# Performance work log

Measured on AMD Instinct MI355X. Metric: run time of the kernel, lower is better.

## Reference

```python
"""Hybrid decoder trunk: parallel head groups (Hymba-style) of a chunked gated-DeltaNet linear attention
and a causal multi-scale pooling mixer sharing one combined input projection and one output projection,
followed by a gated MLP with a causal depthwise convolution (ConvFFN), pre-RMSNorm, plain residual adds
and one final RMSNorm.

Inputs:  x (BATCH, SEQ, D_MODEL) float32, per-layer parameters stacked over a leading DEPTH axis.
Output:  (BATCH, SEQ, D_MODEL).
"""
import math
import jax, jax.numpy as jnp
from jax import lax

D_MODEL = 2048
BATCH = 4
SEQ = 2048
DEPTH = 1

MIX_WIDTH = D_MODEL
DN_WIDTH = MIX_WIDTH // 2
DN_HEAD_DIM = 128
DN_HEADS = DN_WIDTH // DN_HEAD_DIM
POOL_WIDTH = MIX_WIDTH - DN_WIDTH
POOL_WINDOWS = (2, 4, 8, 16)
POOL_GROUPS = len(POOL_WINDOWS)
POOL_GROUP_DIM = POOL_WIDTH // POOL_GROUPS
SHORT_CONV = 4
CHUNK = 64
D_FF = 5632
FFN_CONV = 3
EPS = 1e-6
IN_WIDTH = 4 * DN_WIDTH + 2 * DN_HEADS + POOL_WIDTH


def rms_norm(x, w):
    xf = x.astype(jnp.float32)
    y = xf * lax.rsqrt(jnp.mean(xf * xf, axis=-1, keepdims=True) + EPS)
    return (y * w.astype(jnp.float32)).astype(x.dtype)


def l2norm(x):
    return x * lax.rsqrt(jnp.sum(x * x, axis=-1, keepdims=True) + EPS)


def causal_dwconv(x, w, b=None):
    K = w.shape[0]
    S = x.shape[1]
    xp = jnp.pad(x, ((0, 0), (K - 1, 0), (0, 0)))
    y = w[0] * xp[:, :S]
    for j in range(1, K):
        y = y + w[j] * xp[:, j:j + S]
    if b is not None:
        y = y + b
    return y


def chunk_gated_delta_rule(q, k, v, beta, g):
    """Gated delta rule S_t = exp(g_t)(I - b_t k_t k_t^T) S_{t-1} + b_t k_t v_t^T, o_t = S_t^T q_t.
    q,k (B,H,S,dk) l2-normalised, v (B,H,S,dv), beta,g (B,H,S); all float32. Returns (B,H,S,dv)."""
    B, H, S, dk = q.shape
    dv = v.shape[-1]
    n = S // CHUNK
    q = q * (dk ** -0.5)
    rs = lambda t: t.reshape(B, H, n, CHUNK, *t.shape[3:])
    q, k, v, beta, g = rs(q), rs(k), rs(v), rs(beta), rs(g)
    g = jnp.cumsum(g, axis=-1)
    k_beta = k * beta[..., None]
    v_beta = v * beta[..., None]
    idx = jnp.arange(CHUNK)
    causal = idx[:, None] >= idx[None, :]
    strict = idx[:, None] > idx[None, :]
    decay = jnp.exp(jnp.where(causal, g[..., :, None] - g[..., None, :], -jnp.inf))
    L = jnp.where(strict, jnp.einsum('bhncd,bhnmd->bhncm', k_beta, k) * decay, 0.0)
    eye = jnp.eye(CHUNK, dtype=q.dtype)
    rhs = jnp.concatenate([v_beta, k_beta * jnp.exp(g)[..., None]], axis=-1)
    sol = lax.linalg.triangular_solve(L + eye, rhs, left_side=True, lower=True, unit_diagonal=True)
    value, k_cum = sol[..., :dv], sol[..., dv:]
    qk = jnp.einsum('bhncd,bhnmd->bhncm', q, k) * decay
    q_g = q * jnp.exp(g)[..., None]
    k_tail = k * jnp.exp(g[..., -1:] - g)[..., None]
    g_last = jnp.exp(g[..., -1])
    xs = tuple(jnp.moveaxis(t, 2, 0) for t in (qk, q_g, k_tail, value, k_cum, g_last))

    def step(state, inp):
        qk_c, qg_c, kt_c, v_c, kc_c, gl_c = inp
        v_new = v_c - jnp.einsum('bhcd,bhde->bhce', kc_c, state)
        o = jnp.einsum('bhcd,bhde->bhce', qg_c, state) + jnp.einsum('bhcm,bhme->bhce', qk_c, v_new)
        state = state * gl_c[..., None, None] + jnp.einsum('bhcd,bhce->bhde', kt_c, v_new)
        return state, o

    state0 = jnp.zeros((B, H, dk, dv), dtype=q.dtype)
    _, o = lax.scan(step, state0, xs)
    return jnp.moveaxis(o, 0, 2).reshape(B, H, S, dv)


def multiscale_pool(u, pool_w, pool_scale):
    """Causal PoolFormer token mixer: per channel group, trailing-window mean (window 2/4/8/16,
    cumulative-sum form, count excludes padding) minus the token, per-group linear map, per-channel scale."""
    B, S, _ = u.shape
    uf = u.astype(jnp.float32).reshape(B, S, POOL_GROUPS, POOL_GROUP_DIM)
    csum = jnp.cumsum(uf, axis=1)
    pos = jnp.arange(1, S + 1, dtype=jnp.float32)[None, :, None]
    pooled = []
    for gi, w in enumerate(POOL_WINDOWS):
        c = csum[:, :, gi]
        prev = jnp.pad(c, ((0, 0), (w, 0), (0, 0)))[:, :S]
        pooled.append((c - prev) / jnp.minimum(pos, float(w)) - uf[:, :, gi])
    d = jnp.stack(pooled, axis=2)
    y = jnp.einsum('bsgc,gcd->bsgd', d, pool_w.astype(jnp.float32)).reshape(B, S, POOL_WIDTH)
    return (y * pool_scale.astype(jnp.float32)).astype(u.dtype)


def hybrid_layer(x, norm1_w, w_in, conv_qkv_w, a_log, dt_bias, out_norm_w, pool_w, pool_scale,
                 w_out, norm2_w, w_up, conv_ffn_w, conv_ffn_b, w_down):
    B, S, _ = x.shape
    f32 = jnp.float32
    h = rms_norm(x, norm1_w)
    proj = h @ w_in
    cuts = [3 * DN_WIDTH, 4 * DN_WIDTH, 4 * DN_WIDTH + DN_HEADS, 4 * DN_WIDTH + 2 * DN_HEADS]
    qkv, z, beta_logit, a_logit, u = jnp.split(proj, cuts, axis=-1)
    qkv = jax.nn.silu(causal_dwconv(qkv, conv_qkv_w))
    q, k, v = jnp.split(qkv, 3, axis=-1)
    to_heads = lambda t: t.reshape(B, S, DN_HEADS, DN_HEAD_DIM).transpose(0, 2, 1, 3).astype(f32)
    q = l2norm(to_heads(q))
    k = l2norm(to_heads(k))
    v = to_heads(v)
    beta = jax.nn.sigmoid(beta_logit.astype(f32)).transpose(0, 2, 1)
    g = (-jnp.exp(a_log.astype(f32)) *
         jax.nn.softplus(a_logit.astype(f32) + dt_bias.astype(f32))).transpose(0, 2, 1)
    o = chunk_gated_delta_rule(q, k, v, beta, g).transpose(0, 2, 1, 3)
    o = rms_norm(o, out_norm_w) * jax.nn.silu(z.reshape(B, S, DN_HEADS, DN_HEAD_DIM).astype(f32))
    o_dn = o.reshape(B, S, DN_WIDTH).astype(x.dtype)
    o_pool = multiscale_pool(u, pool_w, pool_scale)
    x = x + jnp.concatenate([o_dn, o_pool], axis=-1) @ w_out
    h = rms_norm(x, norm2_w)
    up = causal_dwconv(h @ w_up, conv_ffn_w, conv_ffn_b)
    gate, val = jnp.split(up, 2, axis=-1)
    x = x + (jax.nn.silu(gate) * val) @ w_down
    return x


def setup_inputs(seed: int = 0) -> dict:
    key = jax.random.key(seed)
    ks = jax.random.split(key, 17)
    nrm = lambda k, shape, s: jax.random.normal(k, shape, dtype=jnp.float32) * s
    L = DEPTH
    dt = jnp.exp(jax.random.uniform(ks[5], (L, DN_HEADS), minval=math.log(1e-3), maxval=math.log(0.1)))
    return {
        "x": nrm(ks[0], (BATCH, SEQ, D_MODEL), 1.0),
        "norm1_w": 1.0 + nrm(ks[1], (L, D_MODEL), 0.02),
        "w_in": nrm(ks[2], (L, D_MODEL, IN_WIDTH), D_MODEL ** -0.5),
        "conv_qkv_w": nrm(ks[3], (L, SHORT_CONV, 3 * DN_WIDTH), SHORT_CONV ** -0.5),
        "a_log": jnp.log(jax.random.uniform(ks[4], (L, DN_HEADS), minval=1.0, maxval=16.0)),
        "dt_bias": dt + jnp.log(-jnp.expm1(-dt)),
        "out_norm_w": 1.0 + nrm(ks[6], (L, DN_HEAD_DIM), 0.02),
        "pool_w": nrm(ks[7], (L, POOL_GROUPS, POOL_GROUP_DIM, POOL_GROUP_DIM), POOL_GROUP_DIM ** -0.5),
        "pool_scale": 1.0 + nrm(ks[8], (L, POOL_WIDTH), 0.02),
        "w_out": nrm(ks[9], (L, MIX_WIDTH, D_MODEL), MIX_WIDTH ** -0.5),
        "norm2_w": 1.0 + nrm(ks[10], (L, D_MODEL), 0.02),
        "w_up": nrm(ks[11], (L, D_MODEL, 2 * D_FF), D_MODEL ** -0.5),
        "conv_ffn_w": nrm(ks[12], (L, FFN_CONV, 2 * D_FF), FFN_CONV ** -0.5),
        "conv_ffn_b": nrm(ks[13], (L, 2 * D_FF), 0.01),
        "w_down": nrm(ks[14], (L, D_FF, D_MODEL), D_FF ** -0.5),
        "final_norm_w": 1.0 + nrm(ks[15], (D_MODEL,), 0.02),
    }


def reference(x, norm1_w, w_in, conv_qkv_w, a_log, dt_bias, out_norm_w, pool_w, pool_scale,
              w_out, norm2_w, w_up, conv_ffn_w, conv_ffn_b, w_down, final_norm_w):
    for l in range(DEPTH):
        x = hybrid_layer(x, norm1_w[l], w_in[l], conv_qkv_w[l], a_log[l], dt_bias[l], out_norm_w[l],
                         pool_w[l], pool_scale[l], w_out[l], norm2_w[l], w_up[l], conv_ffn_w[l],
                         conv_ffn_b[l], w_down[l])
    return rms_norm(x, final_norm_w)
```

## Files before the change

kernel.hip:

```cpp
#include <hip/hip_runtime.h>
#include <hip/hip_cooperative_groups.h>
#include <cstdio>
#include <cstdint>
namespace cg = cooperative_groups;

#ifndef ONE_LAUNCH
#define ONE_LAUNCH 1
#endif

#ifndef PLIST
#define PLIST 0,1,2,3,4,5,6,7,8
#endif
#define LAS __attribute__((address_space(3)))
typedef unsigned short bf16_t;
typedef short bf16x8 __attribute__((ext_vector_type(8)));
typedef float f32x4 __attribute__((ext_vector_type(4)));
typedef float f32x2 __attribute__((ext_vector_type(2)));
typedef float f32x16 __attribute__((ext_vector_type(16)));
typedef unsigned u32x4 __attribute__((ext_vector_type(4)));
typedef unsigned u32x2 __attribute__((ext_vector_type(2)));
typedef __bf16 bf16x2_t __attribute__((ext_vector_type(2)));

__device__ __forceinline__ unsigned pk2(float lo, float hi) { f32x2 v = {lo, hi}; bf16x2_t r = __builtin_convertvector(v, bf16x2_t); return __builtin_bit_cast(unsigned, r); }
__device__ __forceinline__ float bflo(unsigned w) { return __uint_as_float(w << 16); }
// ... 199 lines not shown
#undef PG8_LDB
#undef PG8_MMA
#undef PG8_WAIT_V
#undef PG8_WAIT_L
#undef PG8_BAR
#undef PG8_SCHED
}
}

struct EpiProj {
    static constexpr bool PERM = true;
    bf16_t* P; float* logits; const float* rstd;
    __device__ __forceinline__ void operator()(const f32x4 (&acc)[2][2][4][2], const pg8::Unit& u, int wr, int wc, int fr, int fq) const {
        const int row0 = u.pm * 256 + wr * 64 + fr;
        if (u.pn < 20) {
            const int col0 = u.pn * 256 + wc * 32 + 8 * fq;
#pragma unroll
            for (int ai = 0; ai < 2; ++ai)
#pragma unroll
                for (int m = 0; m < 4; ++m) { const int row = row0 + ai * 128 + m * 16; const float rs = rstd[row]; bf16_t* rowp = P + (size_t)row * NPROJ + col0;
#pragma unroll
                    for (int bj = 0; bj < 2; ++bj) { const f32x4 v0 = acc[ai][bj][m][0] * rs, v1 = acc[ai][bj][m][1] * rs;
                        u32x4 w; w.x = pk2(v0[0], v0[1]); w.y = pk2(v0[2], v0[3]); w.z = pk2(v1[0], v1[1]); w.w = pk2(v1[2], v1[3]);
                        *(u32x4*)(rowp + bj * 128) = w; } }
        } else if (wc == 0 && fq < 2) {
#pragma unroll
            for (int ai = 0; ai < 2; ++ai)
#pragma unroll
                for (int m = 0; m < 4; ++m) { const int row = row0 + ai * 128 + m * 16; const float rs = rstd[row]; float* lp = logits + (size_t)row * 16 + 8 * fq;
                    *(f32x4*)lp = acc[ai][0][m][0] * rs; *(f32x4*)(lp + 4) = acc[ai][0][m][1] * rs; }
        }
    }
};
struct EpiBf {
    static constexpr bool PERM = true;
    bf16_t* O; int ldc; int colbase; const float* ssq;
    __device__ __forceinline__ void operator()(const f32x4 (&acc)[2][2][4][2], const pg8::Unit& u, int wr, int wc, int fr, int fq) const {
        const int row0 = u.pm * 256 + wr * 64 + fr; const int col0 = colbase + u.pn * 256 + wc * 32 + 8 * fq;
#pragma unroll
        for (int ai = 0; ai < 2; ++ai)
#pragma unroll
            for (int m = 0; m < 4; ++m) { const int row = row0 + ai * 128 + m * 16; const float rs = ssq ? rsqrtf(ssq[row] * (1.0f / DM) + EPS) : 1.0f; bf16_t* rowp = O + (size_t)row * ldc + col0;
#pragma unroll
                for (int bj = 0; bj < 2; ++bj) { const f32x4 v0 = acc[ai][bj][m][0] * rs, v1 = acc[ai][bj][m][1] * rs;
                    u32x4 w; w.x = pk2(v0[0], v0[1]); w.y = pk2(v0[2], v0[3]); w.z = pk2(v1[0], v1[1]); w.w = pk2(v1[2], v1[3]);
                    *(u32x4*)(rowp + bj * 128) = w; } }
    }
};
struct EpiRes {
    static constexpr bool PERM = false;
    const float* base; float* out; bf16_t* ob; float* ssq;
    __device__ __forceinline__ void operator()(const f32x4 (&acc)[2][2][4][2], const pg8::Unit& u, int wr, int wc, int fr, int fq) const {
        const int row0 = u.pm * 256 + wr * 64 + fr, col0 = u.pn * 256 + wc * 32 + 4 * fq;
#pragma unroll
        for (int ai = 0; ai < 2; ++ai)
#pragma unroll
            for (int m = 0; m < 4; ++m) { const int row = row0 + ai * 128 + m * 16; const size_t off = (size_t)row * DM + col0; float ss = 0.f;
#pragma unroll
                for (int bj = 0; bj < 2; ++bj)
#pragma unroll
                    for (int n = 0; n < 2; ++n) { const f32x4 b = *(const f32x4*)(base + off + bj * 128 + n * 16); const f32x4 v = b + acc[ai][bj][m][n];
                        *(f32x4*)(out + off + bj * 128 + n * 16) = v; ss += (v[0] * v[0] + v[1] * v[1]) + (v[2] * v[2] + v[3] * v[3]);
                        if (ob) { u32x2 w; w.x = pk2(v[0], v[1]); w.y = pk2(v[2], v[3]); *(u32x2*)(ob + off + bj * 128 + n * 16) = w; } }
                ss += __shfl_xor(ss, 16); ss += __shfl_xor(ss, 32);
                if (fq == 0) atomicAdd(ssq + row, ss);
                asm volatile("" ::: "memory"); }
    }
};

struct Params { const float* in[16]; float* out; unsigned char* ws; int ph_lo, ph_hi; };
enum { I_X = 0, I_N1W, I_WIN, I_CONVQ, I_ALOG, I_DTB, I_ONW, I_POOLW, I_POOLS, I_WOUT, I_N2W, I_WUP, I_CONVF, I_CONVFB, I_WDOWN, I_FNW };

__device__ __forceinline__ void tr_item(const float* W, int ldw, int col0, int nvalid, bf16_t* WT, int ldk, int row0, int k0, const float* kscale, const float* nscale, LAS float* scr, int lane) {
    const int n = lane & 31;
#pragma unroll 8
    for (int i = 0; i < 32; ++i) { const int kk = 2 * i + (lane >> 5); float v = (n < nvalid) ? W[(size_t)(k0 + kk) * ldw + col0 + n] : 0.f; if (kscale) v *= kscale[k0 + kk]; scr[kk * 33 + n] = v; }
    asm volatile("s_waitcnt lgkmcnt(0)" ::: "memory");
    const int c = lane & 7;
#pragma unroll
    for (int j = 0; j < 4; ++j) { const int nn = (lane >> 3) + 8 * j; const LAS float* s = scr + (8 * c) * 33 + nn; const float sc = nscale ? nscale[nn] : 1.0f;
        u32x4 o; o.x = pk2(s[0 * 33] * sc, s[1 * 33] * sc); o.y = pk2(s[2 * 33] * sc, s[3 * 33] * sc); o.z = pk2(s[4 * 33] * sc, s[5 * 33] * sc); o.w = pk2(s[6 * 33] * sc, s[7 * 33] * sc);
        *(u32x4*)(WT + (size_t)(row0 + nn) * ldk + k0 + 8 * c) = o; }
    asm volatile("s_waitcnt lgkmcnt(0)" ::: "memory");
}

__device__ __forceinline__ void tr64_item(const float* W, int ldw, int col0, bf16_t* WT, int ldk, int row0, int k0, const float* kscale, const float* nscale, LAS float* scr, int lane) {
    f32x4 v[16];
    const int l15 = lane & 15, lq = lane >> 4;
#pragma unroll
    for (int i = 0; i < 16; ++i) v[i] = *(const f32x4*)(W + (size_t)(k0 + 4 * i + lq) * ldw + col0 + 4 * l15);
    if (kscale) {
#pragma unroll
        for (int i = 0; i < 16; ++i) v[i] = v[i] * kscale[k0 + 4 * i + lq];
    }
#pragma unroll
    for (int i = 0; i < 16; ++i) { LAS float* d = scr + (4 * i + lq) * 65 + 4 * l15; d[0] = v[i][0]; d[1] = v[i][1]; d[2] = v[i][2]; d[3] = v[i][3]; }
    asm volatile("s_waitcnt lgkmcnt(0)" ::: "memory");
    const int c = lane & 7;
#pragma unroll
    for (int j = 0; j < 8; ++j) { const int nn = (lane >> 3) + 8 * j; const LAS float* sp = scr + (8 * c) * 65 + nn; const float sc = nscale ? nscale[nn] : 1.0f;
        u32x4 o; o.x = pk2(sp[0 * 65] * sc, sp[1 * 65] * sc); o.y = pk2(sp[2 * 65] * sc, sp[3 * 65] * sc); o.z = pk2(sp[4 * 65] * sc, sp[5 * 65] * sc); o.w = pk2(sp[6 * 65] * sc, sp[7 * 65] * sc);
        *(u32x4*)(WT + (size_t)(row0 + nn) * ldk + k0 + 8 * c) = o; }
    asm volatile("s_waitcnt lgkmcnt(0)" ::: "memory");
}
__device__ __forceinline__ float wave_sum(float v) {
#pragma unroll
    for (int o = 1; o < 64; o <<= 1) v += __shfl_xor(v, o);
    return v;
}
__device__ __forceinline__ void phase_prep(const Params& p, LAS unsigned char* lds) {
    const int tid = threadIdx.x, lane = tid & 63, wave = tid >> 6;
    const int gw = blockIdx.x * 8 + wave, NGW = gridDim.x * 8;
    unsigned char* ws = p.ws;
    LAS float* scr = (LAS float*)(lds + wave * 16640);
    bf16_t* WinT = (bf16_t*)(ws + OFF_WIN); bf16_t* WoutT = (bf16_t*)(ws + OFF_WOUT); bf16_t* PoolT = (bf16_t*)(ws + OFF_POOLT);
    constexpr int I_A = 32 * 64, I_B = 32 * 16, I_C = 32, I_O = 32 * 32, I_P = 64;
    constexpr int NIT = I_A + I_B + I_C + I_O + I_P;
    for (int it = gw; it < NIT; it += NGW) {
        int r = it;
        if (r < I_A) { const int kb = r / 64, nb = r % 64; tr64_item(p.in[I_WIN], INW, 64 * nb, WinT, DM, 64 * nb, 64 * kb, p.in[I_N1W], nullptr, scr, lane); continue; } r -= I_A;
        if (r < I_B) { const int kb = r / 16, nb = r % 16; tr64_item(p.in[I_WIN], INW, 4112 + 64 * nb, WinT, DM, 4096 + 64 * nb, 64 * kb, p.in[I_N1W], nullptr, scr, lane); continue; } r -= I_B;
        if (r < I_C) { tr_item(p.in[I_WIN], INW, 4096, 16, WinT, DM, 5120, 64 * r, p.in[I_N1W], nullptr, scr, lane); continue; } r -= I_C;
        if (r < I_O) { const int kb = r / 32, nb = r % 32; tr64_item(p.in[I_WOUT], DM, 64 * nb, WoutT, DM, 64 * nb, 64 * kb, nullptr, nullptr, scr, lane); continue; } r -= I_O;
        { const int g = r / 16, kb = (r % 16) / 4, nb = r % 4; tr64_item(p.in[I_POOLW] + (size_t)g * 65536, 256, 64 * nb, PoolT + (size_t)g * 65536, 256, 64 * nb, 64 * kb, nullptr, p.in[I_POOLS] + g * 256 + 64 * nb, scr, lane); }
    }
    { u32x4* z = (u32x4*)(WinT + (size_t)5152 * DM); const int nz = (N1 - 5152) * DM / 8;
      for (int i = blockIdx.x * 512 + tid; i < nz; i += gridDim.x * 512) z[i] = (u32x4){0u, 0u, 0u, 0u}; }
    { float* z = (float*)(ws + OFF_SSQ2); for (int i = blockIdx.x * 512 + tid; i < 2 * MTOK; i += gridDim.x * 512) z[i] = 0.f; }
    bf16_t* XB = (bf16_t*)(ws + OFF_XB); float* rstd1 = (float*)(ws + OFF_RSTD1);
    for (int m = gw; m < MTOK; m += NGW) {
        const f32x4* xr = (const f32x4*)(p.in[I_X] + (size_t)m * DM) + lane; f32x4 v[8]; float s = 0.f;
#pragma unroll
        for (int j = 0; j < 8; ++j) { v[j] = xr[64 * j]; s += (v[j][0] * v[j][0] + v[j][1] * v[j][1]) + (v[j][2] * v[j][2] + v[j][3] * v[j][3]); }
        s = wave_sum(s);
        if (lane == 0) rstd1[m] = rsqrtf(s * (1.0f / DM) + EPS);
        u32x2* o = (u32x2*)(XB + (size_t)m * DM) + lane;
#pragma unroll
        for (int j = 0; j < 8; ++j) { u32x2 w; w.x = pk2(v[j][0], v[j][1]); w.y = pk2(v[j][2], v[j][3]); o[64 * j] = w; }
    }
}


__device__ __forceinline__ void phase_prep2(const Params& p, LAS unsigned char* lds, int vw, int nvw) {
    const int lane = threadIdx.x & 63, wave = threadIdx.x >> 6;
    LAS float* scr = (LAS float*)(lds + wave * 16640);
    bf16_t* WupT = (bf16_t*)(p.ws + OFF_WUP); bf16_t* WdownT = (bf16_t*)(p.ws + OFF_WDOWN);
    constexpr int I_U = 32 * 176, I_D = 88 * 32;
    for (int it = vw; it < I_U + I_D; it += nvw) {
        if (it < I_U) { const int kb = it / 176, nb = it % 176; tr64_item(p.in[I_WUP], NUP, 64 * nb, WupT, DM, 64 * nb, 64 * kb, p.in[I_N2W], nullptr, scr, lane); }
        else { const int r = it - I_U, kb = r / 32, nb = r % 32; tr64_item(p.in[I_WDOWN], DM, 64 * nb, WdownT, DFF, 64 * nb, 64 * kb, nullptr, nullptr, scr, lane); }
    }
}

constexpr int CP_Q = 0, CP_K = 33792, CP_V = 67584, CP_L = 101376, CP_MISC = 118784;
__device__ __forceinline__ void chunk_prep(const Params& p, LAS unsigned char* lds, int item) {
    const int tid = threadIdx.x, lane = tid & 63, wave = tid >> 6;
    const int b = item >> 8, h = (item >> 5) & 7, n = item & 31;
    const int t0 = b * SEQ + n * CH, tl0 = n * CH;
    unsigned char* ws = p.ws;
    const bf16_t* proj = (const bf16_t*)(ws + OFF_PROJ);
    const float* logits = (const float*)(ws + OFF_LOGIT);
    unsigned char* cb = ws + OFF_CHUNK + (size_t)item * CHUNK_BYTES;
    float* value_o = (float*)cb; bf16_t* kcum_o = (bf16_t*)(cb + 32768); bf16_t* qg_o = (bf16_t*)(cb + 49152); bf16_t* ktT_o = (bf16_t*)(cb + 65536); bf16_t* qk_o = (bf16_t*)(cb + 81920);
    LAS float* qS = (LAS float*)(lds + CP_Q); LAS float* kS = (LAS float*)(lds + CP_K); LAS float* vS = (LAS float*)(lds + CP_V); LAS float* Ls = (LAS float*)(lds + CP_L);
    LAS float* betaS = (LAS float*)(lds + CP_MISC); LAS float* gcS = betaS + 64; LAS float* sclk = betaS + 128; LAS float* egS = betaS + 192; LAS float* etS = betaS + 256;
    const float* cw = p.in[I_CONVQ];
    for (int it = tid; it < 3072; it += 512) {
        const int mat = it >> 10, r = (it & 1023) >> 4, c = (it & 15) * 8;
        const int col = mat * 1024 + h * HD + c;
        float a[8];
#pragma unroll
        for (int e = 0; e < 8; ++e) a[e] = 0.f;
#pragma unroll
        for (int j = 0; j < 4; ++j) {
            if (tl0 + r - 3 + j >= 0) {
                const u32x4 raw = *(const u32x4*)(proj + (size_t)(t0 + r - 3 + j) * NPROJ + col);
                const f32x4 w0 = *(const f32x4*)(cw + j * 3072 + col), w1 = *(const f32x4*)(cw + j * 3072 + col + 4);
                a[0] += w0[0] * bflo(raw.x); a[1] += w0[1] * bfhi(raw.x); a[2] += w0[2] * bflo(raw.y); a[3] += w0[3] * bfhi(raw.y);
                a[4] += w1[0] * bflo(raw.z); a[5] += w1[1] * bfhi(raw.z); a[6] += w1[2] * bflo(raw.w); a[7] += w1[3] * bfhi(raw.w);
            }
        }
        LAS float* dst = (mat == 0 ? qS : (mat == 1 ? kS : vS)) + r * 132 + c;
        *(LAS f32x4*)dst = (f32x4){silu_f(a[0]), silu_f(a[1]), silu_f(a[2]), silu_f(a[3])};
        *(LAS f32x4*)(dst + 4) = (f32x4){silu_f(a[4]), silu_f(a[5]), silu_f(a[6]), silu_f(a[7])};
    }
    __syncthreads();
    {
        const int row = tid >> 2, part = tid & 3;
        LAS float* base = (row < 64 ? qS + row * 132 : kS + (row - 64) * 132) + part * 32;
        f32x4 v[8]; float ss = 0.f;
#pragma unroll
        for (int e = 0; e < 8; ++e) { v[e] = *(LAS f32x4*)(base + 4 * e); ss += (v[e][0] * v[e][0] + v[e][1] * v[e][1]) + (v[e][2] * v[e][2] + v[e][3] * v[e][3]); }
        ss += __shfl_xor(ss, 1); ss += __shfl_xor(ss, 2);
        const float sc = rsqrtf(ss + EPS) * (row < 64 ? 0.08838834764831845f : 1.0f);
#pragma unroll
        for (int e = 0; e < 8; ++e) *(LAS f32x4*)(base + 4 * e) = v[e] * sc;
    }
    if (wave == 0) {
        const float lb = logits[(size_t)(t0 + lane) * 16 + h], la = logits[(size_t)(t0 + lane) * 16 + 8 + h];
        const float beta = 1.0f / (1.0f + __expf(-lb));
        const float x = la + p.in[I_DTB][h];
        const float sp = fmaxf(x, 0.f) + log1pf(__expf(-fabsf(x)));
        float g = -__expf(p.in[I_ALOG][h]) * sp;
#pragma unroll
        for (int o = 1; o < 64; o <<= 1) { const float t = __shfl_up(g, o); if (lane >= o) g += t; }
        const float gl = __shfl(g, 63);
        const float eg = __expf(g);
        betaS[lane] = beta; gcS[lane] = g; sclk[lane] = beta * eg; egS[lane] = eg; etS[lane] = __expf(gl - g);
        if (lane == 63) ((float*)(ws + OFF_GLAST))[item] = eg;
    }
    __syncthreads();
    {
        const int half = tid >> 8, t = tid & 255, ty = t >> 4, tx = t & 15;
        const LAS float* A = half ? qS : kS;
        float acc[4][4];
#pragma unroll
        for (int i = 0; i < 4; ++i)
#pragma unroll
            for (int j = 0; j < 4; ++j) acc[i][j] = 0.f;
#pragma unroll 4
        for (int d = 0; d < HD; d += 4) {
            f32x4 av[4], bv[4];
#pragma unroll
            for (int i = 0; i < 4; ++i) { av[i] = *(const LAS f32x4*)(A + (ty + 16 * i) * 132 + d); bv[i] = *(const LAS f32x4*)(kS + (tx + 16 * i) * 132 + d); }
#pragma unroll
            for (int i = 0; i < 4; ++i)
#pragma unroll
                for (int j = 0; j < 4; ++j) acc[i][j] += (av[i][0] * bv[j][0] + av[i][1] * bv[j][1]) + (av[i][2] * bv[j][2] + av[i][3] * bv[j][3]);
        }
#pragma unroll
        for (int i = 0; i < 4; ++i)
#pragma unroll
            for (int j = 0; j < 4; ++j) { const int ii = ty + 16 * i, jj = tx + 16 * j;
                const float dec = (ii >= jj) ? __expf(gcS[ii] - gcS[jj]) : 0.f;
                if (half == 0) Ls[ii * 68 + jj] = (ii > jj) ? betaS[ii] * acc[i][j] * dec : 0.f;
                else { const unsigned w = pk2(acc[i][j] * dec, 0.f); qk_o[ii * 64 + jj] = (bf16_t)(w & 0xffffu); } }
    }
    __syncthreads();
    if (tid < 256) {
        const int c = tid;
        unsigned msb = (c < 128) ? (unsigned)(CP_V + 4 * c) : (unsigned)(CP_K + 4 * (c - 128)), sclb = (c < 128) ? (unsigned)CP_MISC : (unsigned)(CP_MISC + 512), lsb = CP_L;
        asm volatile("" : "+v"(msb), "+v"(sclb), "+v"(lsb));
        const LAS float* Msrc = (const LAS float*)(lds + msb);
        const LAS float* scl = (const LAS float*)(lds + sclb);
        const LAS float* Lsr = (const LAS float*)(lds + lsb);
        float sol[64];
#pragma unroll
        for (int i = 0; i < 64; ++i) {
            float a = Msrc[i * 132] * scl[i];
#pragma unroll
            for (int j4 = 0; j4 < i; j4 += 4) {
                const f32x4 l = *(const LAS f32x4*)(Lsr + i * 68 + j4);
                a -= l[0] * sol[j4];
                if (j4 + 1 < i) a -= l[1] * sol[j4 + 1];
                if (j4 + 2 < i) a -= l[2] * sol[j4 + 2];
                if (j4 + 3 < i) a -= l[3] * sol[j4 + 3];
            }
            sol[i] = a;
            if (c < 128) value_o[i * 128 + c] = a;
            else { const unsigned w = pk2(-a, 0.f); kcum_o[i * 128 + (c - 128)] = (bf16_t)(w & 0xffffu); }
        }
    } else {
        const int t = tid - 256;
        for (int it = t; it < 1024; it += 256) { const int i = it >> 4, c = (it & 15) * 8; const float e = egS[i];
            const f32x4 a = *(const LAS f32x4*)(qS + i * 132 + c) * e, bq = *(const LAS f32x4*)(qS + i * 132 + c + 4) * e;
            u32x4 w; w.x = pk2(a[0], a[1]); w.y = pk2(a[2], a[3]); w.z = pk2(bq[0], bq[1]); w.w = pk2(bq[2], bq[3]);
            *(u32x4*)(qg_o + i * 128 + c) = w; }
        for (int it = t; it < 1024; it += 256) { const int d = it & 127, i0 = (it >> 7) * 8; float v[8];
#pragma unroll
            for (int e = 0; e < 8; ++e) v[e] = kS[(i0 + e) * 132 + d] * etS[i0 + e];
            u32x4 w; w.x = pk2(v[0], v[1]); w.y = pk2(v[2], v[3]); w.z = pk2(v[4], v[5]); w.w = pk2(v[6], v[7]);
            *(u32x4*)(ktT_o + d * 64 + i0) = w; }
    }
    __syncthreads();
}
__device__ __forceinline__ void pool_diff(const Params& p) {
    unsigned char* ws = p.ws;
    const bf16_t* proj = (const bf16_t*)(ws + OFF_PROJ); bf16_t* dp = (bf16_t*)(ws + OFF_DPOOL);
    for (int it = blockIdx.x * 512 + threadIdx.x; it < MTOK * 128; it += gridDim.x * 512) {
        const int t = it >> 7, c = (it & 127) * 8, g = c >> 8, w = 2 << g, tl = t & (SEQ - 1);
        const int cnt = (tl + 1 < w) ? tl + 1 : w;
        const bf16_t* src = proj + (size_t)t * NPROJ + 4096 + c;
        float s[8], u0[8];
        { const u32x4 raw = *(const u32x4*)src; u0[0] = bflo(raw.x); u0[1] = bfhi(raw.x); u0[2] = bflo(raw.y); u0[3] = bfhi(raw.y); u0[4] = bflo(raw.z); u0[5] = bfhi(raw.z); u0[6] = bflo(raw.w); u0[7] = bfhi(raw.w); }
#pragma unroll
        for (int e = 0; e < 8; ++e) s[e] = u0[e];
        for (int j = 1; j < cnt; ++j) { const u32x4 raw = *(const u32x4*)(src - (size_t)j * NPROJ);
            s[0] += bflo(raw.x); s[1] += bfhi(raw.x); s[2] += bflo(raw.y); s[3] += bfhi(raw.y); s[4] += bflo(raw.z); s[5] += bfhi(raw.z); s[6] += bflo(raw.w); s[7] += bfhi(raw.w); }
        const float inv = 1.0f / (float)cnt;
        u32x4 o; o.x = pk2(s[0] * inv - u0[0], s[1] * inv - u0[1]); o.y = pk2(s[2] * inv - u0[2], s[3] * inv - u0[3]); o.z = pk2(s[4] * inv - u0[4], s[5] * inv - u0[5]); o.w = pk2(s[6] * inv - u0[6], s[7] * inv - u0[7]);
        *(u32x4*)(dp + (size_t)t * 1024 + c) = o;
    }
}

constexpr int SC_KC = 0, SC_QG = 16896, SC_KT = 33792, SC_QK = 51200, SC_OT = 59904;
__device__ __forceinline__ bf16x8 packh(const f32x16& x, int s) {
    u32x4 r; r.x = pk2(x[8 * s + 0], x[8 * s + 1]); r.y = pk2(x[8 * s + 2], x[8 * s + 3]); r.z = pk2(x[8 * s + 4], x[8 * s + 5]); r.w = pk2(x[8 * s + 6], x[8 * s + 7]);
    return __builtin_bit_cast(bf16x8, r);
}
__device__ __forceinline__ bf16x8 frag_rd(const LAS unsigned char* base, int byteoff) {
    const u32x2 lo = *(const LAS u32x2*)(base + byteoff), hi = *(const LAS u32x2*)(base + byteoff + 16);
    u32x4 r; r.x = lo.x; r.y = lo.y; r.z = hi.x; r.w = hi.y; return __builtin_bit_cast(bf16x8, r);
}
__device__ __forceinline__ void scan_phase(const Params& p, LAS unsigned char* lds, int bh) {
    const int tid = threadIdx.x, lane = tid & 63, wave = __builtin_amdgcn_readfirstlane(tid >> 6);
    const int b = bh >> 3, h = bh & 7;
    unsigned char* ws = p.ws;
    const bf16_t* proj = (const bf16_t*)(ws + OFF_PROJ); bf16_t* mix = (bf16_t*)(ws + OFF_MIX);
    const float* glast = (const float*)(ws + OFF_GLAST);
    const int r = lane & 31, hh = lane >> 5;
    f32x16 S[4]; bf16x8 Sb[8];
#pragma unroll
    for (int i = 0; i < 4; ++i)
#pragma unroll
        for (int e = 0; e < 16; ++e) S[i][e] = 0.f;
#pragma unroll
    for (int i = 0; i < 8; ++i) Sb[i] = (bf16x8){0, 0, 0, 0, 0, 0, 0, 0};
    const int frow = tid >> 3, fpart = tid & 7;
    float onw[16];
#pragma unroll
    for (int e = 0; e < 16; ++e) onw[e] = p.in[I_ONW][16 * fpart + e];
    LAS float* oT = (LAS float*)(lds + SC_OT);
    for (int n = 0; n < NCH; ++n) {
        const int item = bh * 32 + n, t0 = b * SEQ + n * CH;
        const unsigned char* cb = ws + OFF_CHUNK + (size_t)item * CHUNK_BYTES;
        for (int it = tid; it < 3584; it += 512) {
            int q = it; const unsigned char* src; int dst;
            if (q < 1024) { src = cb + 32768 + q * 16; dst = SC_KC + (q >> 4) * 264 + (q & 15) * 16; }
            else if (q < 2048) { q -= 1024; src = cb + 49152 + q * 16; dst = SC_QG + (q >> 4) * 264 + (q & 15) * 16; }
            else if (q < 3072) { q -= 2048; src = cb + 65536 + q * 16; dst = SC_KT + (q >> 3) * 136 + (q & 7) * 16; }
            else { q -= 3072; src = cb + 81920 + q * 16; dst = SC_QK + (q >> 3) * 136 + (q & 7) * 16; }
            const u32x4 v = *(const u32x4*)src;
            *(LAS u32x2*)(lds + dst) = (u32x2){v.x, v.y}; *(LAS u32x2*)(lds + dst + 8) = (u32x2){v.z, v.w};
        }
        f32x16 vn[2];
        if (wave < 4) {
            const float* val = (const float*)cb;
#pragma unroll
            for (int mi = 0; mi < 2; ++mi)
#pragma unroll
                for (int i = 0; i < 16; ++i) vn[mi][i] = val[(32 * mi + (i & 3) + 8 * (i >> 2) + 4 * hh) * 128 + 32 * wave + r];
        }
        __syncthreads();
        if (wave < 4) {
            const float gl = glast[item];
            f32x16 o[2];
#pragma unroll
            for (int mi = 0; mi < 2; ++mi) {
#pragma unroll
                for (int e = 0; e < 16; ++e) o[mi][e] = 0.f;
#pragma unroll
                for (int ks = 0; ks < 8; ++ks) {
                    const int off = (32 * mi + r) * 264 + (16 * ks + 4 * hh) * 2;
                    vn[mi] = __builtin_amdgcn_mfma_f32_32x32x16_bf16(frag_rd(lds + SC_KC, off), Sb[ks], vn[mi], 0, 0, 0);
                    o[mi] = __builtin_amdgcn_mfma_f32_32x32x16_bf16(frag_rd(lds + SC_QG, off), Sb[ks], o[mi], 0, 0, 0);
                }
            }
            bf16x8 vb[4];
#pragma unroll
            for (int ks = 0; ks < 4; ++ks) vb[ks] = packh(vn[ks >> 1], ks & 1);
#pragma unroll
            for (int mi = 0; mi < 2; ++mi)
#pragma unroll
                for (int ks = 0; ks < 4; ++ks)
                    o[mi] = __builtin_amdgcn_mfma_f32_32x32x16_bf16(frag_rd(lds + SC_QK, (32 * mi + r) * 136 + (16 * ks + 4 * hh) * 2), vb[ks], o[mi], 0, 0, 0);
#pragma unroll
            for (int mt = 0; mt < 4; ++mt) {
                S[mt] = S[mt] * gl;
#pragma unroll
                for (int ks = 0; ks < 4; ++ks)
                    S[mt] = __builtin_amdgcn_mfma_f32_32x32x16_bf16(frag_rd(lds + SC_KT, (32 * mt + r) * 136 + (16 * ks + 4 * hh) * 2), vb[ks], S[mt], 0, 0, 0);
                Sb[2 * mt] = packh(S[mt], 0); Sb[2 * mt + 1] = packh(S[mt], 1);
            }
#pragma unroll
            for (int mi = 0; mi < 2; ++mi)
#pragma unroll
                for (int i = 0; i < 16; ++i) oT[(32 * mi + (i & 3) + 8 * (i >> 2) + 4 * hh) * 132 + 32 * wave + r] = o[mi][i];
        }
        __syncthreads();
        {
            f32x4 v[4]; float ss = 0.f;
#pragma unroll
            for (int e = 0; e < 4; ++e) { v[e] = *(const LAS f32x4*)(oT + frow * 132 + 16 * fpart + 4 * e); ss += (v[e][0] * v[e][0] + v[e][1] * v[e][1]) + (v[e][2] * v[e][2] + v[e][3] * v[e][3]); }
            ss += __shfl_xor(ss, 1); ss += __shfl_xor(ss, 2); ss += __shfl_xor(ss, 4);
            const float rs = rsqrtf(ss * (1.0f / HD) + EPS);
            const bf16_t* zp = proj + (size_t)(t0 + frow) * NPROJ + 3072 + h * HD + 16 * fpart;
            const u32x4 z0 = *(const u32x4*)zp, z1 = *(const u32x4*)(zp + 8);
            float zf[16] = {bflo(z0.x), bfhi(z0.x), bflo(z0.y), bfhi(z0.y), bflo(z0.z), bfhi(z0.z), bflo(z0.w), bfhi(z0.w), bflo(z1.x), bfhi(z1.x), bflo(z1.y), bfhi(z1.y), bflo(z1.z), bfhi(z1.z), bflo(z1.w), bfhi(z1.w)};
            float ov[16];
#pragma unroll
            for (int e = 0; e < 16; ++e) ov[e] = v[e >> 2][e & 3] * rs * onw[e] * silu_f(zf[e]);
            u32x4 w0, w1; w0.x = pk2(ov[0], ov[1]); w0.y = pk2(ov[2], ov[3]); w0.z = pk2(ov[4], ov[5]); w0.w = pk2(ov[6], ov[7]);
            w1.x = pk2(ov[8], ov[9]); w1.y = pk2(ov[10], ov[11]); w1.z = pk2(ov[12], ov[13]); w1.w = pk2(ov[14], ov[15]);
            bf16_t* mp = mix + (size_t)(t0 + frow) * DM + h * HD + 16 * fpart;
            *(u32x4*)mp = w0; *(u32x4*)(mp + 8) = w1;
        }
    }
    __syncthreads();
}

__device__ __forceinline__ void act_phase(const Params& p) {
    unsigned char* ws = p.ws;
    const bf16_t* up = (const bf16_t*)(ws + OFF_UP); bf16_t* act = (bf16_t*)(ws + OFF_ACT);
    const float* cw = p.in[I_CONVF]; const float* cbias = p.in[I_CONVFB];
    constexpr int NCG = DFF / 8, RB = 32;
    for (int it = blockIdx.x * 512 + threadIdx.x; it < (MTOK / RB) * NCG; it += gridDim.x * 512) {
        const int cgp = it % NCG, rb = it / NCG, c = cgp * 8, t0 = rb * RB;
        float wg[3][8], wv[3][8], bg[8], bv[8];
#pragma unroll
        for (int j = 0; j < 3; ++j)
#pragma unroll
            for (int e = 0; e < 8; ++e) { wg[j][e] = cw[j * NUP + c + e]; wv[j][e] = cw[j * NUP + DFF + c + e]; }
#pragma unroll
        for (int e = 0; e < 8; ++e) { bg[e] = cbias[c + e]; bv[e] = cbias[DFF + c + e]; }
        float g2[8], g1[8], v2[8], v1[8];
        const bool first = ((t0 & (SEQ - 1)) == 0);
#pragma unroll
        for (int e = 0; e < 8; ++e) { g2[e] = 0.f; g1[e] = 0.f; v2[e] = 0.f; v1[e] = 0.f; }
        if (!first) {
            const u32x4 a = *(const u32x4*)(up + (size_t)(t0 - 2) * NUP + c), b2 = *(const u32x4*)(up + (size_t)(t0 - 1) * NUP + c);
            const u32x4 cc = *(const u32x4*)(up + (size_t)(t0 - 2) * NUP + DFF + c), d = *(const u32x4*)(up + (size_t)(t0 - 1) * NUP + DFF + c);
            g2[0] = bflo(a.x); g2[1] = bfhi(a.x); g2[2] = bflo(a.y); g2[3] = bfhi(a.y); g2[4] = bflo(a.z); g2[5] = bfhi(a.z); g2[6] = bflo(a.w); g2[7] = bfhi(a.w);
            g1[0] = bflo(b2.x); g1[1] = bfhi(b2.x); g1[2] = bflo(b2.y); g1[3] = bfhi(b2.y); g1[4] = bflo(b2.z); g1[5] = bfhi(b2.z); g1[6] = bflo(b2.w); g1[7] = bfhi(b2.w);
            v2[0] = bflo(cc.x); v2[1] = bfhi(cc.x); v2[2] = bflo(cc.y); v2[3] = bfhi(cc.y); v2[4] = bflo(cc.z); v2[5] = bfhi(cc.z); v2[6] = bflo(cc.w); v2[7] = bfhi(cc.w);
            v1[0] = bflo(d.x); v1[1] = bfhi(d.x); v1[2] = bflo(d.y); v1[3] = bfhi(d.y); v1[4] = bflo(d.z); v1[5] = bfhi(d.z); v1[6] = bflo(d.w); v1[7] = bfhi(d.w);
        }
#pragma unroll 4
        for (int rr = 0; rr < RB; ++rr) {
            const int t = t0 + rr;
            const u32x4 a = *(const u32x4*)(up + (size_t)t * NUP + c), d = *(const u32x4*)(up + (size_t)t * NUP + DFF + c);
            float g0[8] = {bflo(a.x), bfhi(a.x), bflo(a.y), bfhi(a.y), bflo(a.z), bfhi(a.z), bflo(a.w), bfhi(a.w)};
            float v0[8] = {bflo(d.x), bfhi(d.x), bflo(d.y), bfhi(d.y), bflo(d.z), bfhi(d.z), bflo(d.w), bfhi(d.w)};
            float o[8];
#pragma unroll
            for (int e = 0; e < 8; ++e) {
                const float G = wg[0][e] * g2[e] + wg[1][e] * g1[e] + wg[2][e] * g0[e] + bg[e];
                const float V = wv[0][e] * v2[e] + wv[1][e] * v1[e] + wv[2][e] * v0[e] + bv[e];
                o[e] = silu_f(G) * V; g2[e] = g1[e]; g1[e] = g0[e]; v2[e] = v1[e]; v1[e] = v0[e];
            }
            u32x4 w; w.x = pk2(o[0], o[1]); w.y = pk2(o[2], o[3]); w.z = pk2(o[4], o[5]); w.w = pk2(o[6], o[7]);
            *(u32x4*)(act + (size_t)t * DFF + c) = w;
        }
    }
}
__device__ __forceinline__ void final_phase(const Params& p) {
    const float* ssq3 = (const float*)(p.ws + OFF_SSQ3); const float* fw = p.in[I_FNW];
    f32x4* o = (f32x4*)p.out;
    for (int i = blockIdx.x * 512 + threadIdx.x; i < MTOK * DM / 4; i += gridDim.x * 512) {
        const int row = i >> 9, c4 = i & 511;
        const float rs = rsqrtf(ssq3[row] * (1.0f / DM) + EPS);
        const f32x4 w = *(const f32x4*)(fw + 4 * c4);
        o[i] = o[i] * rs * w;
    }
}

constexpr int NPHASE = 9;
template <bool COOP>
__global__ void __launch_bounds__(512, 2) mk_fwd(Params p) {
    extern __shared__ __attribute__((aligned(16))) unsigned char lds_raw[];
    LAS unsigned char* lds = (LAS unsigned char*)lds_raw;
    unsigned char* ws = p.ws;
    const int lo = p.ph_lo, hi = p.ph_hi;
    const int G = gridDim.x, bid = blockIdx.x;
#define IN(k) (lo <= (k) && (k) < hi)
#define SEAM(k) do { if (COOP) { if ((k) + 1 < hi) xcd_barrier(bar); } } while (0)
    XcdBarrier bar; bar.bar = (unsigned*)(ws + OFF_BAR); bar.x = 0; bar.st = (volatile LAS unsigned*)(lds + LDS_MISC);
    if (COOP) {
        if (hi > 1000) cg::this_grid().sync();
        if (threadIdx.x < 4) ((LAS unsigned*)(lds + LDS_MISC))[threadIdx.x] = 0u;
        __syncthreads();
        bar = xcd_barrier_post((unsigned*)(ws + OFF_BAR), (volatile LAS unsigned*)(lds + LDS_MISC));
    }
    if (IN(0)) { phase_prep(p, lds); SEAM(0); }
    if (IN(1)) {
        pg8::Gemm g{(const bf16_t*)(ws + OFF_XB), (const bf16_t*)(ws + OFF_WIN), MTOK, N1, DM, DM, DM, 0};
        pg8::StaticOrder S; S.init(MTOK, N1, G, bid);
        EpiProj E{(bf16_t*)(ws + OFF_PROJ), (float*)(ws + OFF_LOGIT), (const float*)(ws + OFF_RSTD1)};
        pg8::gemm_phase<EpiProj>(lds, g, S, E);
        SEAM(1);
    }
    if (IN(2)) {
        for (int item = bid; item < 1024; item += G) chunk_prep(p, lds, item);
        pool_diff(p);
        SEAM(2);
    }
    if (IN(3)) {
        if (bid < 32) scan_phase(p, lds, bid);
        else {
            pg8::Gemm g{(const bf16_t*)(ws + OFF_DPOOL), (const bf16_t*)(ws + OFF_POOLT), MTOK, 1024, 256, 1024, 256, 512};
            pg8::StaticOrder S; S.init(MTOK, 1024, G - 32, bid - 32);
            EpiBf E{(bf16_t*)(ws + OFF_MIX), DM, 1024, nullptr};
            pg8::gemm_phase<EpiBf>(lds, g, S, E);
            phase_prep2(p, lds, (bid - 32) * 8 + (int)(threadIdx.x >> 6), (G - 32) * 8);
        }
        SEAM(3);
    }
    if (IN(4)) {
        pg8::Gemm g{(const bf16_t*)(ws + OFF_MIX), (const bf16_t*)(ws + OFF_WOUT), MTOK, DM, DM, DM, DM, 0};
        pg8::StaticOrder S; S.init(MTOK, DM, G, bid);
        EpiRes E{p.in[I_X], p.out, (bf16_t*)(ws + OFF_XB), (float*)(ws + OFF_SSQ2)};
        pg8::gemm_phase<EpiRes>(lds, g, S, E);
        SEAM(4);
    }
    if (IN(5)) {
        pg8::Gemm g{(const bf16_t*)(ws + OFF_XB), (const bf16_t*)(ws + OFF_WUP), MTOK, NUP, DM, DM, DM, 0};
        pg8::StaticOrder S; S.init(MTOK, NUP, G, bid);
        EpiBf E{(bf16_t*)(ws + OFF_UP), NUP, 0, (const float*)(ws + OFF_SSQ2)};
        pg8::gemm_phase<EpiBf>(lds, g, S, E);
        SEAM(5);
    }
    if (IN(6)) { act_phase(p); SEAM(6); }
    if (IN(7)) {
        pg8::Gemm g{(const bf16_t*)(ws + OFF_ACT), (const bf16_t*)(ws + OFF_WDOWN), MTOK, DM, DFF, DFF, DFF, 0};
        pg8::StaticOrder S; S.init(MTOK, DM, G, bid);
        EpiRes E{p.out, p.out, nullptr, (float*)(ws + OFF_SSQ3)};
        pg8::gemm_phase<EpiRes>(lds, g, S, E);
        SEAM(7);
    }
    if (IN(8)) { final_phase(p); }
#undef IN
#undef SEAM
}

extern "C" void kernel_launch(void* const* d_in, const int* in_sizes, int n_in, void* d_out, int out_size, void* d_ws, size_t ws_size, hipStream_t stream) {
    static int grid = 0;
    if (!grid) {
        if (n_in != 16 || out_size != MTOK * DM || ws_size < WS_END) { fprintf(stderr, "kernel_launch: unexpected shapes (n_in %d out %d ws %zu, need %zu)\n", n_in, out_size, ws_size, (size_t)WS_END); grid = -1; return; }
        int dev = 0, cus = 0, per_cu = 0;
        hipGetDevice(&dev); hipDeviceGetAttribute(&cus, hipDeviceAttributeMultiprocessorCount, dev);
#if ONE_LAUNCH
        hipFuncSetAttribute((const void*)mk_fwd<true>, hipFuncAttributeMaxDynamicSharedMemorySize, LDS_BYTES);
        hipOccupancyMaxActiveBlocksPerMultiprocessor(&per_cu, mk_fwd<true>, 512, LDS_BYTES);
#else
        hipFuncSetAttribute((const void*)mk_fwd<false>, hipFuncAttributeMaxDynamicSharedMemorySize, LDS_BYTES);
        hipOccupancyMaxActiveBlocksPerMultiprocessor(&per_cu, mk_fwd<false>, 512, LDS_BYTES);
#endif
        if (per_cu < 1) per_cu = 1;
        grid = cus * per_cu;
        if (grid < 64) { fprintf(stderr, "kernel_launch: grid %d too small\n", grid); grid = -1; return; }
    }
    if (grid < 0) return;
    Params p{};
    for (int i = 0; i < 16; ++i) p.in[i] = (const float*)d_in[i];
    p.out = (float*)d_out; p.ws = (unsigned char*)d_ws;
#if ONE_LAUNCH
    p.ph_lo = 0; p.ph_hi = NPHASE;
    void* args[] = {&p};
    if (hipMemsetAsync((unsigned char*)d_ws + OFF_BAR, 0, XCD_BAR_WORDS * 4, stream) != hipSuccess) { fprintf(stderr, "kernel_launch: memset failed\n"); return; }
    hipError_t e = hipLaunchCooperativeKernel((const void*)mk_fwd<true>, dim3(grid), dim3(512), args, LDS_BYTES, stream);
    if (e != hipSuccess) fprintf(stderr, "cooperative launch failed: %s (grid %d)\n", hipGetErrorString(e), grid);
#else
    static const int plist[] = {PLIST};
    for (int ph : plist) { p.ph_lo = ph; p.ph_hi = ph + 1; hipLaunchKernelGGL(mk_fwd<false>, dim3(grid), dim3(512), LDS_BYTES, stream, p); }
#endif
}
```

Measured before the change: 1.352 ms.

## Warp-specialize DeltaNet scan into compute and loader waves with double-buffered output

Splits the chunk scan block into four MFMA compute waves and four loader waves. The loader waves prefetch the next chunk's K/Q/KT/QK tiles into registers and write them to LDS, and they run the RMSNorm/gating finalize of the previous chunk from a double-buffered output tile. Meanwhile the compute waves prefetch the next value tile and run the state recurrence. This takes global-load latency and finalize work off the serial recurrence path. In exchange it raises register pressure from the 14-entry staging arrays, adds a second LDS output buffer, and relies on hand-written barrier pairing between the two wave groups.

```diff
diff --git a/kernel.hip b/kernel.hip
--- a/kernel.hip
+++ b/kernel.hip
@@ -525,100 +525,150 @@
     const u32x2 lo = *(const LAS u32x2*)(base + byteoff), hi = *(const LAS u32x2*)(base + byteoff + 16);
     u32x4 r; r.x = lo.x; r.y = lo.y; r.z = hi.x; r.w = hi.y; return __builtin_bit_cast(bf16x8, r);
 }
+#define SC_BAR() do { asm volatile("s_waitcnt lgkmcnt(0)" ::: "memory"); __builtin_amdgcn_s_barrier(); asm volatile("" ::: "memory"); } while (0)
+__device__ __forceinline__ void scan_compute(const Params& p, LAS unsigned char* lds, int bh, int wave, int lane) {
+    unsigned char* ws = p.ws;
+    const float* glast = (const float*)(ws + OFF_GLAST) + bh * 32;
+    const int r = lane & 31, hh = lane >> 5;
+    const unsigned char* cb0 = ws + OFF_CHUNK + (size_t)(bh * 32) * CHUNK_BYTES;
+    const int voff = (4 * hh) * 128 + 32 * wave + r;
+    f32x16 S[4]; bf16x8 Sb[8]; f32x16 vn[2];
+#pragma unroll
+    for (int i = 0; i < 4; ++i)
+#pragma unroll
+        for (int e = 0; e < 16; ++e) S[i][e] = 0.f;
+#pragma unroll
+    for (int i = 0; i < 8; ++i) Sb[i] = (bf16x8){0, 0, 0, 0, 0, 0, 0, 0};
+    {
+        const float* val = (const float*)cb0 + voff;
+#pragma unroll
+        for (int mi = 0; mi < 2; ++mi)
+#pragma unroll
+            for (int i = 0; i < 16; ++i) vn[mi][i] = val[(32 * mi + (i & 3) + 8 * (i >> 2)) * 128];
+    }
+    SC_BAR();
+    for (int n = 0; n < NCH; ++n) {
+        LAS float* oT = (LAS float*)(lds + SC_OT + (n & 1) * 33792);
+        f32x16 vnx[2];
+        {
+            const int nn = (n + 1 < NCH) ? n + 1 : n;
+            const float* val = (const float*)(cb0 + (size_t)nn * CHUNK_BYTES) + voff;
+#pragma unroll
+            for (int mi = 0; mi < 2; ++mi)
+#pragma unroll
+                for (int i = 0; i < 16; ++i) vnx[mi][i] = val[(32 * mi + (i & 3) + 8 * (i >> 2)) * 128];
+        }
+        const float gl = glast[n];
+        f32x16 o[2];
+#pragma unroll
+        for (int mi = 0; mi < 2; ++mi) {
+#pragma unroll
+            for (int e = 0; e < 16; ++e) o[mi][e] = 0.f;
+#pragma unroll
+            for (int ks = 0; ks < 8; ++ks) {
+                const int off = (32 * mi + r) * 264 + (16 * ks + 4 * hh) * 2;
+                vn[mi] = __builtin_amdgcn_mfma_f32_32x32x16_bf16(frag_rd(lds + SC_KC, off), Sb[ks], vn[mi], 0, 0, 0);
+                o[mi] = __builtin_amdgcn_mfma_f32_32x32x16_bf16(frag_rd(lds + SC_QG, off), Sb[ks], o[mi], 0, 0, 0);
+            }
+        }
+        bf16x8 vb[4];
+#pragma unroll
+        for (int ks = 0; ks < 4; ++ks) vb[ks] = packh(vn[ks >> 1], ks & 1);
+#pragma unroll
+        for (int mi = 0; mi < 2; ++mi)
+#pragma unroll
+            for (int ks = 0; ks < 4; ++ks)
+                o[mi] = __builtin_amdgcn_mfma_f32_32x32x16_bf16(frag_rd(lds + SC_QK, (32 * mi + r) * 136 + (16 * ks + 4 * hh) * 2), vb[ks], o[mi], 0, 0, 0);
+#pragma unroll
+        for (int mi = 0; mi < 2; ++mi)
+#pragma unroll
+            for (int i = 0; i < 16; ++i) oT[(32 * mi + (i & 3) + 8 * (i >> 2) + 4 * hh) * 132 + 32 * wave + r] = o[mi][i];
+#pragma unroll
+        for (int mt = 0; mt < 4; ++mt) {
+            S[mt] = S[mt] * gl;
+#pragma unroll
+            for (int ks = 0; ks < 4; ++ks)
+                S[mt] = __builtin_amdgcn_mfma_f32_32x32x16_bf16(frag_rd(lds + SC_KT, (32 * mt + r) * 136 + (16 * ks + 4 * hh) * 2), vb[ks], S[mt], 0, 0, 0);
+            Sb[2 * mt] = packh(S[mt], 0); Sb[2 * mt + 1] = packh(S[mt], 1);
+        }
+        vn[0] = vnx[0]; vn[1] = vnx[1];
+        SC_BAR();
+        SC_BAR();
+    }
+}
+__device__ __forceinline__ void scan_finalize(const LAS float* oP, const u32x4 (&zr)[4], const float (&onw)[32], bf16_t* mp) {
+    f32x4 v[8]; float ss = 0.f;
+#pragma unroll
+    for (int e = 0; e < 8; ++e) { v[e] = *(const LAS f32x4*)(oP + 4 * e); ss += (v[e][0] * v[e][0] + v[e][1] * v[e][1]) + (v[e][2] * v[e][2] + v[e][3] * v[e][3]); }
+    ss += __shfl_xor(ss, 1); ss += __shfl_xor(ss, 2);
+    const float rs = rsqrtf(ss * (1.0f / HD) + EPS);
+#pragma unroll
+    for (int q = 0; q < 4; ++q) {
+        const f32x4 a = v[2 * q] * rs, c2 = v[2 * q + 1] * rs; const u32x4 z = zr[q];
+        u32x4 w;
+        w.x = pk2(a[0] * onw[8 * q + 0] * silu_f(bflo(z.x)), a[1] * onw[8 * q + 1] * silu_f(bfhi(z.x)));
+        w.y = pk2(a[2] * onw[8 * q + 2] * silu_f(bflo(z.y)), a[3] * onw[8 * q + 3] * silu_f(bfhi(z.y)));
+        w.z = pk2(c2[0] * onw[8 * q + 4] * silu_f(bflo(z.z)), c2[1] * onw[8 * q + 5] * silu_f(bfhi(z.z)));
+        w.w = pk2(c2[2] * onw[8 * q + 6] * silu_f(bflo(z.w)), c2[3] * onw[8 * q + 7] * silu_f(bfhi(z.w)));
+        *(u32x4*)(mp + 8 * q) = w;
+    }
+}
+__device__ __forceinline__ void scan_loader(const Params& p, LAS unsigned char* lds, int bh, int lt) {
+    unsigned char* ws = p.ws;
+    const int b = bh >> 3, h = bh & 7;
+    const bf16_t* proj = (const bf16_t*)(ws + OFF_PROJ); bf16_t* mix = (bf16_t*)(ws + OFF_MIX);
+    const unsigned char* src0 = ws + OFF_CHUNK + (size_t)(bh * 32) * CHUNK_BYTES + 32768 + lt * 16;
+    const int frow = lt >> 2, fpart = lt & 3;
+    int sdst[14];
+#pragma unroll
+    for (int i = 0; i < 14; ++i) {
+        int q = lt + 256 * i;
+        if (i < 4) sdst[i] = SC_KC + (q >> 4) * 264 + (q & 15) * 16;
+        else if (i < 8) { q -= 1024; sdst[i] = SC_QG + (q >> 4) * 264 + (q & 15) * 16; }
+        else if (i < 12) { q -= 2048; sdst[i] = SC_KT + (q >> 3) * 136 + (q & 7) * 16; }
+        else { q -= 3072; sdst[i] = SC_QK + (q >> 3) * 136 + (q & 7) * 16; }
+    }
+    float onw[32];
+#pragma unroll
+    for (int e = 0; e < 32; ++e) onw[e] = p.in[I_ONW][32 * fpart + e];
+    u32x4 stg[14];
+#pragma unroll
+    for (int i = 0; i < 14; ++i) stg[i] = *(const u32x4*)(src0 + i * 4096);
+#pragma unroll
+    for (int i = 0; i < 14; ++i) { *(LAS u32x2*)(lds + sdst[i]) = (u32x2){stg[i].x, stg[i].y}; *(LAS u32x2*)(lds + sdst[i] + 8) = (u32x2){stg[i].z, stg[i].w}; }
+    SC_BAR();
+    const bf16_t* zbase = proj + (size_t)(b * SEQ + frow) * NPROJ + 3072 + h * HD + 32 * fpart;
+    bf16_t* mbase = mix + (size_t)(b * SEQ + frow) * DM + h * HD + 32 * fpart;
+    for (int n = 0; n < NCH; ++n) {
+        u32x4 zr[4];
+        if (n >= 1) {
+#pragma unroll
+            for (int q = 0; q < 4; ++q) zr[q] = *(const u32x4*)(zbase + (size_t)(n - 1) * CH * NPROJ + 8 * q);
+        }
+        {
+            const int nn = (n + 1 < NCH) ? n + 1 : n;
+#pragma unroll
+            for (int i = 0; i < 14; ++i) stg[i] = *(const u32x4*)(src0 + (size_t)nn * CHUNK_BYTES + i * 4096);
+        }
+        if (n >= 1) scan_finalize((const LAS float*)(lds + SC_OT + ((n - 1) & 1) * 33792) + frow * 132 + 32 * fpart, zr, onw, mbase + (size_t)(n - 1) * CH * DM);
+        SC_BAR();
+        if (n + 1 < NCH) {
+#pragma unroll
+            for (int i = 0; i < 14; ++i) { *(LAS u32x2*)(lds + sdst[i]) = (u32x2){stg[i].x, stg[i].y}; *(LAS u32x2*)(lds + sdst[i] + 8) = (u32x2){stg[i].z, stg[i].w}; }
+        }
+        SC_BAR();
+    }
+    {
+        u32x4 zr[4];
+#pragma unroll
+        for (int q = 0; q < 4; ++q) zr[q] = *(const u32x4*)(zbase + (size_t)(NCH - 1) * CH * NPROJ + 8 * q);
+        scan_finalize((const LAS float*)(lds + SC_OT + ((NCH - 1) & 1) * 33792) + frow * 132 + 32 * fpart, zr, onw, mbase + (size_t)(NCH - 1) * CH * DM);
+    }
+}
 __device__ __forceinline__ void scan_phase(const Params& p, LAS unsigned char* lds, int bh) {
-    const int tid = threadIdx.x, lane = tid & 63, wave = __builtin_amdgcn_readfirstlane(tid >> 6);
-    const int b = bh >> 3, h = bh & 7;
-    unsigned char* ws = p.ws;
-    const bf16_t* proj = (const bf16_t*)(ws + OFF_PROJ); bf16_t* mix = (bf16_t*)(ws + OFF_MIX);
-    const float* glast = (const float*)(ws + OFF_GLAST);
-    const int r = lane & 31, hh = lane >> 5;
-    f32x16 S[4]; bf16x8 Sb[8];
-#pragma unroll
-    for (int i = 0; i < 4; ++i)
-#pragma unroll
-        for (int e = 0; e < 16; ++e) S[i][e] = 0.f;
-#pragma unroll
-    for (int i = 0; i < 8; ++i) Sb[i] = (bf16x8){0, 0, 0, 0, 0, 0, 0, 0};
-    const int frow = tid >> 3, fpart = tid & 7;
-    float onw[16];
-#pragma unroll
-    for (int e = 0; e < 16; ++e) onw[e] = p.in[I_ONW][16 * fpart + e];
-    LAS float* oT = (LAS float*)(lds + SC_OT);
-    for (int n = 0; n < NCH; ++n) {
-        const int item = bh * 32 + n, t0 = b * SEQ + n * CH;
-        const unsigned char* cb = ws + OFF_CHUNK + (size_t)item * CHUNK_BYTES;
-        for (int it = tid; it < 3584; it += 512) {
-            int q = it; const unsigned char* src; int dst;
-            if (q < 1024) { src = cb + 32768 + q * 16; dst = SC_KC + (q >> 4) * 264 + (q & 15) * 16; }
-            else if (q < 2048) { q -= 1024; src = cb + 49152 + q * 16; dst = SC_QG + (q >> 4) * 264 + (q & 15) * 16; }
-            else if (q < 3072) { q -= 2048; src = cb + 65536 + q * 16; dst = SC_KT + (q >> 3) * 136 + (q & 7) * 16; }
-            else { q -= 3072; src = cb + 81920 + q * 16; dst = SC_QK + (q >> 3) * 136 + (q & 7) * 16; }
-            const u32x4 v = *(const u32x4*)src;
-            *(LAS u32x2*)(lds + dst) = (u32x2){v.x, v.y}; *(LAS u32x2*)(lds + dst + 8) = (u32x2){v.z, v.w};
-        }
-        f32x16 vn[2];
-        if (wave < 4) {
-            const float* val = (const float*)cb;
-#pragma unroll
-            for (int mi = 0; mi < 2; ++mi)
-#pragma unroll
-                for (int i = 0; i < 16; ++i) vn[mi][i] = val[(32 * mi + (i & 3) + 8 * (i >> 2) + 4 * hh) * 128 + 32 * wave + r];
-        }
-        __syncthreads();
-        if (wave < 4) {
-            const float gl = glast[item];
-            f32x16 o[2];
-#pragma unroll
-            for (int mi = 0; mi < 2; ++mi) {
-#pragma unroll
-                for (int e = 0; e < 16; ++e) o[mi][e] = 0.f;
-#pragma unroll
-                for (int ks = 0; ks < 8; ++ks) {
-                    const int off = (32 * mi + r) * 264 + (16 * ks + 4 * hh) * 2;
-                    vn[mi] = __builtin_amdgcn_mfma_f32_32x32x16_bf16(frag_rd(lds + SC_KC, off), Sb[ks], vn[mi], 0, 0, 0);
-                    o[mi] = __builtin_amdgcn_mfma_f32_32x32x16_bf16(frag_rd(lds + SC_QG, off), Sb[ks], o[mi], 0, 0, 0);
-                }
-            }
-            bf16x8 vb[4];
-#pragma unroll
-            for (int ks = 0; ks < 4; ++ks) vb[ks] = packh(vn[ks >> 1], ks & 1);
-#pragma unroll
-            for (int mi = 0; mi < 2; ++mi)
-#pragma unroll
-                for (int ks = 0; ks < 4; ++ks)
-                    o[mi] = __builtin_amdgcn_mfma_f32_32x32x16_bf16(frag_rd(lds + SC_QK, (32 * mi + r) * 136 + (16 * ks + 4 * hh) * 2), vb[ks], o[mi], 0, 0, 0);
-#pragma unroll
-            for (int mt = 0; mt < 4; ++mt) {
-                S[mt] = S[mt] * gl;
-#pragma unroll
-                for (int ks = 0; ks < 4; ++ks)
-                    S[mt] = __builtin_amdgcn_mfma_f32_32x32x16_bf16(frag_rd(lds + SC_KT, (32 * mt + r) * 136 + (16 * ks + 4 * hh) * 2), vb[ks], S[mt], 0, 0, 0);
-                Sb[2 * mt] = packh(S[mt], 0); Sb[2 * mt + 1] = packh(S[mt], 1);
-            }
-#pragma unroll
-            for (int mi = 0; mi < 2; ++mi)
-#pragma unroll
-                for (int i = 0; i < 16; ++i) oT[(32 * mi + (i & 3) + 8 * (i >> 2) + 4 * hh) * 132 + 32 * wave + r] = o[mi][i];
-        }
-        __syncthreads();
-        {
-            f32x4 v[4]; float ss = 0.f;
-#pragma unroll
-            for (int e = 0; e < 4; ++e) { v[e] = *(const LAS f32x4*)(oT + frow * 132 + 16 * fpart + 4 * e); ss += (v[e][0] * v[e][0] + v[e][1] * v[e][1]) + (v[e][2] * v[e][2] + v[e][3] * v[e][3]); }
-            ss += __shfl_xor(ss, 1); ss += __shfl_xor(ss, 2); ss += __shfl_xor(ss, 4);
-            const float rs = rsqrtf(ss * (1.0f / HD) + EPS);
-            const bf16_t* zp = proj + (size_t)(t0 + frow) * NPROJ + 3072 + h * HD + 16 * fpart;
-            const u32x4 z0 = *(const u32x4*)zp, z1 = *(const u32x4*)(zp + 8);
-            float zf[16] = {bflo(z0.x), bfhi(z0.x), bflo(z0.y), bfhi(z0.y), bflo(z0.z), bfhi(z0.z), bflo(z0.w), bfhi(z0.w), bflo(z1.x), bfhi(z1.x), bflo(z1.y), bfhi(z1.y), bflo(z1.z), bfhi(z1.z), bflo(z1.w), bfhi(z1.w)};
-            float ov[16];
-#pragma unroll
-            for (int e = 0; e < 16; ++e) ov[e] = v[e >> 2][e & 3] * rs * onw[e] * silu_f(zf[e]);
-            u32x4 w0, w1; w0.x = pk2(ov[0], ov[1]); w0.y = pk2(ov[2], ov[3]); w0.z = pk2(ov[4], ov[5]); w0.w = pk2(ov[6], ov[7]);
-            w1.x = pk2(ov[8], ov[9]); w1.y = pk2(ov[10], ov[11]); w1.z = pk2(ov[12], ov[13]); w1.w = pk2(ov[14], ov[15]);
-            bf16_t* mp = mix + (size_t)(t0 + frow) * DM + h * HD + 16 * fpart;
-            *(u32x4*)mp = w0; *(u32x4*)(mp + 8) = w1;
-        }
-    }
+    const int tid = threadIdx.x, wave = __builtin_amdgcn_readfirstlane(tid >> 6);
+    if (wave < 4) scan_compute(p, lds, bh, wave, tid & 63);
+    else scan_loader(p, lds, bh, tid & 255);
     __syncthreads();
 }
 
```

Result: faster. 1.223 ms (-9.6%).
